# Kernel tuning notes

Measured on AMD Instinct MI355X. Metric: run time of the kernel, lower is better.

The kernel has to match this reference:

```python
"""Two-layer interleaved hybrid decoder trunk with adaLN conditioning.

Layer i uses token mixer (i mod 2): even layers use a chunked causal spatial-gating MLP
(gMLP SGU), odd layers use RWKV-7 time mixing. Each layer then applies a squared-ReLU MLP.
Every sub-layer is pre-RMSNorm (no affine) followed by adaLN shift/scale from silu(c), and its
output is multiplied by an adaLN gate before the residual add. A final RMSNorm with gain ends the trunk.

Inputs:  x (BATCH, SEQ, D_MODEL) float32, c (BATCH, D_MODEL) float32, plus parameters.
Output:  (BATCH, SEQ, D_MODEL)
"""
import jax, jax.numpy as jnp
from jax import lax

D_MODEL = 1024
BATCH = 16
SEQ = 4096
DEPTH = 2

N_MIXERS = 2
N_A = (DEPTH + 1) // 2
N_B = DEPTH // 2

CHUNK = 128
SGU_WIDTH = D_MODEL
SGU_GROUPS = 8
SGU_GROUP_DIM = SGU_WIDTH // SGU_GROUPS

RWKV_HEAD = 64
RWKV_HEADS = D_MODEL // RWKV_HEAD
DECAY_LORA = 64
AAA_LORA = 64
GATE_LORA = 160

D_FF = 4 * D_MODEL
N_MOD = 6

RMS_EPS = 1e-6
LN_EPS = 1e-5
GN_EPS = RWKV_HEAD * 1e-5
L2_EPS = 1e-12


def rms_norm(x):
    xf = x.astype(jnp.float32)
    y = xf * lax.rsqrt(jnp.mean(xf * xf, axis=-1, keepdims=True) + RMS_EPS)
    return y.astype(x.dtype)


def layer_norm(x, g, b):
    xf = x.astype(jnp.float32)
    mu = jnp.mean(xf, axis=-1, keepdims=True)
    var = jnp.mean(jnp.square(xf - mu), axis=-1, keepdims=True)
    y = (xf - mu) * lax.rsqrt(var + LN_EPS)
    return y.astype(x.dtype) * g + b


def modulate(h, shift, scale):
    return h * (1 + scale[:, None, :]) + shift[:, None, :]


def token_shift(x):
    return jnp.pad(x[:, :-1], ((0, 0), (1, 0), (0, 0)))


def sgu_mixer(h, w_in, ln_g, ln_b, w_s, b_s, w_out):
    """Chunked causal spatial gating: u * (W_s v + b) within 128-position chunks."""
    B, T, _ = h.shape
    uv = jax.nn.gelu(h @ w_in, approximate=False)
    u, v = jnp.split(uv, 2, axis=-1)
    v = layer_norm(v, ln_g, ln_b)
    vc = v.reshape(B, T // CHUNK, CHUNK, SGU_GROUPS, SGU_GROUP_DIM)
    mask = jnp.tril(jnp.ones((CHUNK, CHUNK), dtype=w_s.dtype))
    sv = jnp.einsum('gts,bcsgd->bctgd', w_s * mask, vc) + b_s.T[:, :, None]
    return (u * sv.reshape(B, T, SGU_WIDTH)) @ w_out


def wkv7_scan(r, w, k, v, a_, b_):
    """RWKV-7 state recurrence. All inputs (B, T, H, N).
    S_t = S_{t-1} diag(w_t) + (S_{t-1} a_t) b_t^T + v_t k_t^T ;  y_t = S_t r_t
    State S: (B, H, N_value, N_key)."""
    B, T, H, N = r.shape
    seq = tuple(jnp.swapaxes(z.astype(jnp.float32), 0, 1) for z in (r, w, k, v, a_, b_))

    def step(S, inp):
        r_t, w_t, k_t, v_t, a_t, b_t = inp
        sa = jnp.einsum('bhij,bhj->bhi', S, a_t)
        S = S * w_t[:, :, None, :] + sa[..., None] * b_t[:, :, None, :] + v_t[..., None] * k_t[:, :, None, :]
        y = jnp.einsum('bhij,bhj->bhi', S, r_t)
        return S, y

    S0 = jnp.zeros((B, H, N, N), jnp.float32)
    _, ys = lax.scan(step, S0, seq)
    return jnp.swapaxes(ys, 0, 1).astype(r.dtype)


def rwkv7_mixer(h, mu, w_in, w0, w1, w2, a0, a1, a2, g1, g2, k_k, k_a, r_k, ln_g, ln_b, w_out):
    """RWKV-7 time mixing (first RWKV layer of the trunk, so no value-residual mixing)."""
    B, T, D = h.shape
    H, N = RWKV_HEADS, RWKV_HEAD
    xx = token_shift(h) - h
    xr, xw, xk, xv, xa, xg = [h + xx * mu[i] for i in range(6)]
    rkv = jnp.einsum('nbtd,dne->nbte', jnp.stack([xr, xk, xv]), w_in.reshape(D, 3, D))
    r, k, v = rkv[0], rkv[1], rkv[2]
    w_log = -jax.nn.softplus(-(w0 + jnp.tanh(xw @ w1) @ w2)) - 0.5
    decay = jnp.exp(-jnp.exp(w_log))
    a = jax.nn.sigmoid(a0 + (xa @ a1) @ a2)
    g = jax.nn.sigmoid(xg @ g1) @ g2
    kk = (k * k_k).reshape(B, T, H, N)
    kkf = kk.astype(jnp.float32)
    kk = (kkf / jnp.maximum(jnp.sqrt(jnp.sum(kkf * kkf, axis=-1, keepdims=True)), L2_EPS)).astype(h.dtype)
    k = k * (1 + (a - 1) * k_a)
    rh = r.reshape(B, T, H, N)
    kh = k.reshape(B, T, H, N)
    vh = v.reshape(B, T, H, N)
    ah = a.reshape(B, T, H, N)
    y = wkv7_scan(rh, decay.reshape(B, T, H, N), kh, vh, -kk, kk * ah)
    yf = y.astype(jnp.float32)
    m = jnp.mean(yf, axis=-1, keepdims=True)
    var = jnp.mean(jnp.square(yf - m), axis=-1, keepdims=True)
    y = ((yf - m) * lax.rsqrt(var + GN_EPS)).astype(h.dtype).reshape(B, T, D) * ln_g + ln_b
    bonus = jnp.sum(rh * kh * r_k, axis=-1, keepdims=True) * vh
    y = y + bonus.reshape(B, T, D)
    return (y * g) @ w_out


def setup_inputs(seed: int = 0) -> dict:
    key = jax.random.key(seed)
    ks = iter(jax.random.split(key, 48))
    D = D_MODEL

    def nrm(shape, scale):
        return jax.random.normal(next(ks), shape, jnp.float32) * scale

    def unif(shape, lo, hi):
        return jax.random.uniform(next(ks), shape, jnp.float32, lo, hi)

    return {
        "x": nrm((BATCH, SEQ, D), 1.0),
        "c": nrm((BATCH, D), 1.0),
        "ada_w": nrm((DEPTH, D, N_MOD * D), 0.3 * D ** -0.5),
        "ada_b": nrm((DEPTH, N_MOD * D), 0.02),
        "mlp_w1": nrm((DEPTH, D, D_FF), D ** -0.5),
        "mlp_w2": nrm((DEPTH, D_FF, D), D_FF ** -0.5),
        "a_w_in": nrm((N_A, D, 2 * SGU_WIDTH), D ** -0.5),
        "a_ln_g": 1.0 + nrm((N_A, SGU_WIDTH), 0.02),
        "a_ln_b": nrm((N_A, SGU_WIDTH), 0.02),
        "a_w_s": nrm((N_A, SGU_GROUPS, CHUNK, CHUNK), CHUNK ** -0.5),
        "a_b_s": 1.0 + nrm((N_A, SGU_GROUPS, CHUNK), 0.02),
        "a_w_out": nrm((N_A, SGU_WIDTH, D), SGU_WIDTH ** -0.5),
        "b_mu": unif((N_B, 6, D), 0.0, 1.0),
        "b_w_in": nrm((N_B, D, 3 * D), D ** -0.5),
        "b_w0": unif((N_B, D), -7.0, -2.0),
        "b_w1": nrm((N_B, D, DECAY_LORA), D ** -0.5),
        "b_w2": nrm((N_B, DECAY_LORA, D), 0.1 * DECAY_LORA ** -0.5),
        "b_a0": nrm((N_B, D), 0.5),
        "b_a1": nrm((N_B, D, AAA_LORA), D ** -0.5),
        "b_a2": nrm((N_B, AAA_LORA, D), 0.5 * AAA_LORA ** -0.5),
        "b_g1": nrm((N_B, D, GATE_LORA), D ** -0.5),
        "b_g2": nrm((N_B, GATE_LORA, D), GATE_LORA ** -0.5),
        "b_k_k": 0.85 + nrm((N_B, D), 0.02),
        "b_k_a": 1.0 + nrm((N_B, D), 0.02),
        "b_r_k": -0.04 + nrm((N_B, RWKV_HEADS, RWKV_HEAD), 0.02),
        "b_ln_g": 1.0 + nrm((N_B, D), 0.02),
        "b_ln_b": nrm((N_B, D), 0.02),
        "b_w_out": nrm((N_B, D, D), D ** -0.5),
        "final_g": 1.0 + nrm((D,), 0.02),
    }


def reference(x, c, ada_w, ada_b, mlp_w1, mlp_w2,
              a_w_in, a_ln_g, a_ln_b, a_w_s, a_b_s, a_w_out,
              b_mu, b_w_in, b_w0, b_w1, b_w2, b_a0, b_a1, b_a2, b_g1, b_g2,
              b_k_k, b_k_a, b_r_k, b_ln_g, b_ln_b, b_w_out, final_g):
    cond = jax.nn.silu(c)
    for i in range(DEPTH):
        mod = cond @ ada_w[i] + ada_b[i]
        shift1, scale1, gate1, shift2, scale2, gate2 = jnp.split(mod, N_MOD, axis=-1)
        h = modulate(rms_norm(x), shift1, scale1)
        j = i // N_MIXERS
        if i % N_MIXERS == 0:
            mix = sgu_mixer(h, a_w_in[j], a_ln_g[j], a_ln_b[j], a_w_s[j], a_b_s[j], a_w_out[j])
        else:
            mix = rwkv7_mixer(h, b_mu[j], b_w_in[j], b_w0[j], b_w1[j], b_w2[j],
                              b_a0[j], b_a1[j], b_a2[j], b_g1[j], b_g2[j],
                              b_k_k[j], b_k_a[j], b_r_k[j], b_ln_g[j], b_ln_b[j], b_w_out[j])
        x = x + gate1[:, None, :] * mix
        h = modulate(rms_norm(x), shift2, scale2)
        ff = jnp.square(jax.nn.relu(h @ mlp_w1[i])) @ mlp_w2[i]
        x = x + gate2[:, None, :] * ff
    return rms_norm(x) * final_g
```

## Files before the change

kernel.hip:

```cpp
#include <hip/hip_runtime.h>
#include <hip/hip_cooperative_groups.h>
#include <cstdio>
#include <cstdint>
namespace cg = cooperative_groups;

#define LAS __attribute__((address_space(3)))
typedef unsigned short bf16_t;
typedef short bf16x8 __attribute__((ext_vector_type(8)));
typedef float f32x4 __attribute__((ext_vector_type(4)));
typedef float f32x2 __attribute__((ext_vector_type(2)));
typedef unsigned u32x4 __attribute__((ext_vector_type(4)));
typedef unsigned u32x2 __attribute__((ext_vector_type(2)));

constexpr int D = 1024, NB = 16, T = 4096, M = NB * T, FF = 4096, NMOD = 6;
constexpr int NTHREADS = 512, NWAVES = 8;

__device__ __forceinline__ int opaque_tid() { int t = threadIdx.x; asm volatile("" : "+v"(t)); return t; }
__device__ __forceinline__ unsigned cvt_pk_bf16(float lo, float hi) { unsigned r; asm volatile("v_cvt_pk_bf16_f32 %0, %1, %2" : "=v"(r) : "v"(lo), "v"(hi)); return r; }
__device__ __forceinline__ float bf_lo(unsigned u) { return __builtin_bit_cast(float, u << 16); }
__device__ __forceinline__ float bf_hi(unsigned u) { return __builtin_bit_cast(float, u & 0xffff0000u); }
__device__ __forceinline__ float sigmoidf_(float x) { return __builtin_amdgcn_rcpf(1.0f + __expf(-x)); }

namespace pg8 {
constexpr int BM = 256, BK = 64, HALF = 128, HTB = HALF * BK * 2, STAGE_BYTES = 8 * HTB, NXCD = 8, WGM = 8;
__host__ __device__ __forceinline__ int lds_byte(int r, int c) { const int st = (r >> 4) * 2 + (c >> 5), rr = r & 15, cc = c & 31, ob = rr * 64 + cc * 2; return st * 1024 + (ob ^ (((ob >> 9) & 1) << 5)); }
__host__ __device__ __forceinline__ void stage_rc(int b, int& R, int& C) { const int st = b / 1024, sb = b % 1024, swz = sb ^ (((sb >> 9) & 1) << 5); R = (st >> 1) * 16 + swz / 64; C = (st & 1) * 32 + (swz % 64) / 2; }
__host__ __device__ __forceinline__ int perm32(int rho) { const int n = rho >> 4, i = rho & 15; return 8 * (i >> 2) + 4 * n + (i & 3); }

struct Unit { int pm, pn; };
struct Gemm { const bf16_t* A; const bf16_t* Bt; int M, N, K; long asplit; };

struct StaticOrder {
    int nM, nN, nwg, G, c, rev;
    __device__ void init(int M_, int N_, int G_, int c_, int rev_ = 0) { nM = M_ / BM; nN = N_ / BM; nwg = nM * nN; G = G_; c = c_; rev = rev_; }
    __device__ bool next(int i, Unit& u) const {
        const long L = (long)i * G + c; if (L >= nwg) return false;
        int wgid = (int)L; { const int q = nwg / NXCD, r = nwg % NXCD, xcd = wgid % NXCD, off = wgid / NXCD; wgid = (xcd < r ? xcd * (q + 1) : r * (q + 1) + (xcd - r) * q) + off; }
        const int nig = WGM * nN, gid = wgid / nig, fm = gid * WGM, gsz = (nM - fm) < WGM ? (nM - fm) : WGM;
        u.pm = fm + ((wgid % nig) % gsz); u.pn = (wgid % nig) / gsz; if (rev) u.pm = nM - 1 - u.pm; return true;
    }
};

__device__ __forceinline__ f32x2 gelu_pk(f32x2 v) {
    const f32x2 av = __builtin_elementwise_abs(v), d = av * 0.2316418882f + 1.0f;
    f32x2 t; t.x = __builtin_amdgcn_rcpf(d.x); t.y = __builtin_amdgcn_rcpf(d.y);
    f32x2 q = t * 0.5307027145f + (-0.7265760135f); q = q * t + 0.7107068705f; q = q * t + (-0.142248368f); q = q * t + 0.127414796f; q = q * t;
    const f32x2 s = (v * v) * (-0.72134752044f);
    f32x2 e; e.x = __builtin_amdgcn_exp2f(s.x); e.y = __builtin_amdgcn_exp2f(s.y);
    const f32x2 m = v * (q * e), r = v - m;
    f32x2 o; o.x = v.x < 0.f ? m.x : r.x; o.y = v.y < 0.f ? m.y : r.y; return o;
}

template <int ACT  > struct EpiAct {
    static constexpr bool PERM = true;
    bf16_t* O; int ldc;
    __device__ __forceinline__ void operator()(const f32x4 (&acc)[2][2][4][2], const Unit& u, int wr, int wc, int fr, int fq) const {
        const int row0 = u.pm * BM + wr * 64 + fr; const int col0 = u.pn * BM + wc * 32 + 8 * fq;
#pragma unroll
        for (int ai = 0; ai < 2; ++ai)
#pragma unroll
            for (int m = 0; m < 4; ++m) { bf16_t* rowp = O + (size_t)(row0 + ai * HALF + m * 16) * ldc + col0;
#pragma unroll
                for (int bj = 0; bj < 2; ++bj) { f32x4 v0 = acc[ai][bj][m][0], v1 = acc[ai][bj][m][1];
                    if (ACT == 1) { f32x2 a = gelu_pk((f32x2){v0[0], v0[1]}), b = gelu_pk((f32x2){v0[2], v0[3]}), c = gelu_pk((f32x2){v1[0], v1[1]}), d = gelu_pk((f32x2){v1[2], v1[3]});
                        v0 = (f32x4){a.x, a.y, b.x, b.y}; v1 = (f32x4){c.x, c.y, d.x, d.y}; }
                    if (ACT == 2) {
#pragma unroll
                        for (int e = 0; e < 4; ++e) { float p = fmaxf(v0[e], 0.f), q = fmaxf(v1[e], 0.f); v0[e] = p * p; v1[e] = q * q; } }
                    u32x4 w; w.x = cvt_pk_bf16(v0[0], v0[1]); w.y = cvt_pk_bf16(v0[2], v0[3]); w.z = cvt_pk_bf16(v1[0], v1[1]); w.w = cvt_pk_bf16(v1[2], v1[3]);
                    *(u32x4*)(rowp + bj * HALF) = w; } }
    }
};
struct EpiRkvL {
    static constexpr bool PERM = true;
    bf16_t* R; size_t split_stride; bf16_t* L; int pn_off;
    __device__ __forceinline__ void operator()(const f32x4 (&acc)[2][2][4][2], const Unit& u0, int wr, int wc, int fr, int fq) const {
        Unit u = u0; u.pn += pn_off;
        const int row0 = u.pm * BM + wr * 64 + fr;
        bf16_t* base; int ldc, colt, mode;
        if (u.pn < 12) { base = R + (size_t)(u.pn >> 2) * split_stride; colt = (u.pn & 3) * BM; ldc = 1024; mode = 0; }
        else { base = L; colt = (u.pn - 12) * BM; ldc = 512; mode = (u.pn == 12) ? 1 : 2; }
        const int col0 = colt + wc * 32 + 8 * fq;
#pragma unroll
// ... 19 lines not shown
        const int mode = u.pn >> 2;
        const int row0 = u.pm * BM + wr * 64 + fr; const int col0 = (u.pn & 3) * BM + wc * 32 + 8 * fq;
        bf16_t *o0 = O0, *o1 = O1, *o2 = O2; const float *bw = w0, *ba = a0;
        asm volatile("" : "+s"(o0), "+s"(o1), "+s"(o2), "+s"(bw), "+s"(ba));
        bf16_t* base = (mode == 0) ? o0 : ((mode == 1) ? o1 : o2);
        const float* bias = (mode == 0) ? bw : ba;
#pragma unroll
        for (int bj = 0; bj < 2; ++bj) {
            f32x4 b0 = {0.f, 0.f, 0.f, 0.f}, b1 = {0.f, 0.f, 0.f, 0.f};
            if (mode != 2) { b0 = *(const f32x4*)(bias + col0 + bj * HALF); b1 = *(const f32x4*)(bias + col0 + bj * HALF + 4); }
#pragma unroll
            for (int ai = 0; ai < 2; ++ai)
#pragma unroll
                for (int m = 0; m < 4; ++m) { bf16_t* rowp = base + (size_t)(row0 + ai * HALF + m * 16) * 1024 + col0;
                    f32x4 v0 = acc[ai][bj][m][0] + b0, v1 = acc[ai][bj][m][1] + b1;
                    if (mode != 2) {
                        const float sc = (mode == 0) ? -0.87503988f : 1.0f;
#pragma unroll
                        for (int e = 0; e < 4; ++e) { v0[e] = sc * __builtin_amdgcn_rcpf(1.0f + __expf(-v0[e])); v1[e] = sc * __builtin_amdgcn_rcpf(1.0f + __expf(-v1[e])); } }
                    u32x4 w; w.x = cvt_pk_bf16(v0[0], v0[1]); w.y = cvt_pk_bf16(v0[2], v0[3]); w.z = cvt_pk_bf16(v1[0], v1[1]); w.w = cvt_pk_bf16(v1[2], v1[3]);
                    *(u32x4*)(rowp + bj * HALF) = w;
                    if (m & 1) asm volatile("" ::: "memory"); }
        }
    }
};
struct EpiRes {
    static constexpr bool PERM = false;
    const float* base; float* out; const float* gate;
    int gstride;
    __device__ __forceinline__ void operator()(const f32x4 (&acc)[2][2][4][2], const Unit& u, int wr, int wc, int fr, int fq) const {
        const int col0 = u.pn * BM + wc * 32 + 4 * fq;
        const float* gp = gate + (size_t)(u.pm >> 4) * gstride + col0;
        f32x4 gv[2][2];
#pragma unroll
        for (int bj = 0; bj < 2; ++bj)
#pragma unroll
            for (int n = 0; n < 2; ++n) gv[bj][n] = *(const f32x4*)(gp + bj * HALF + n * 16);
#pragma unroll
        for (int ai = 0; ai < 2; ++ai)
#pragma unroll
            for (int m = 0; m < 4; ++m) { const size_t off = (size_t)(u.pm * BM + ai * HALF + wr * 64 + m * 16 + fr) * 1024 + col0;
#pragma unroll
                for (int bj = 0; bj < 2; ++bj)
#pragma unroll
                    for (int n = 0; n < 2; ++n) { const f32x4 bs = *(const f32x4*)(base + off + bj * HALF + n * 16);
                        *(f32x4*)(out + off + bj * HALF + n * 16) = bs + gv[bj][n] * acc[ai][bj][m][n]; } }
    }
};

template <class Epi>
__device__ __forceinline__ void gemm_phase(LAS unsigned char* lds, const Gemm g, const StaticOrder& S, const Epi& E) {
    const int tid = opaque_tid(), wid = __builtin_amdgcn_readfirstlane(tid >> 6), lane = tid & 63, wr = wid >> 2, wc = wid & 3, fr = lane & 15, fq = lane >> 4;
    int K_ = g.K; asm volatile("" : "+s"(K_));
    const int K = K_, nt = K / BK, lda = K_;
    unsigned voffA[2], voffB[2];
#pragma unroll
    for (int i = 0; i < 2; ++i) { int R, C; stage_rc(tid * 16 + i * 8192, R, C); const int Rb = Epi::PERM ? ((R & ~31) + perm32(R & 31)) : R;
        voffA[i] = (unsigned)(R * lda + C) * 2u; voffB[i] = (unsigned)(Rb * K + C) * 2u; }
    const long kstep = (long)(BK * 2);
    const long hstepA = (long)HALF * lda * 2, hstepB = (long)HALF * K * 2, tstepB = 2 * hstepB;
    const unsigned ldsw = (unsigned)wid * 1024u;
    const int aoff = lds_byte(wr * 64 + fr, fq * 8), boff = lds_byte(wc * 32 + fr, fq * 8);
#define PG8_ABASE(u) ((const char*)g.A + ((long)((u).pn >> 2) * g.asplit + (long)(u).pm * BM * (long)lda) * 2)
#define PG8_APTR(base, kt) ((base) + (long)(kt) * kstep)
#define PG8_SA(b, h) (((b) * 2 + (h)) * HTB)
#define PG8_SB(b, h) ((4 + (b) * 2 + (h)) * HTB)
#define PG8_STAGE(bufoff, gbase, voff) do { _Pragma("unroll") for (int _i = 0; _i < 2; ++_i) \
        __builtin_amdgcn_global_load_lds((const unsigned*)((const char*)(gbase) + (voff)[_i]), (LAS unsigned*)(lds + (bufoff) + ldsw + _i * 8192), 16, 0, 0); } while (0)
#define PG8_LDA(dst, b, h) do { _Pragma("unroll") for (int m = 0; m < 4; ++m) _Pragma("unroll") for (int k = 0; k < 2; ++k) dst[m][k] = *(const LAS bf16x8*)(lds + PG8_SA(b, h) + aoff + m * 2048 + k * 1024); } while (0)
#define PG8_LDB(dst, b, h) do { _Pragma("unroll") for (int n = 0; n < 2; ++n) _Pragma("unroll") for (int k = 0; k < 2; ++k) dst[n][k] = *(const LAS bf16x8*)(lds + PG8_SB(b, h) + boff + n * 2048 + k * 1024); } while (0)
#define PG8_MMA(ai, bj, At, Bt) do { __builtin_amdgcn_s_setprio(1); _Pragma("unroll") for (int m = 0; m < 4; ++m) _Pragma("unroll") for (int n = 0; n < 2; ++n) _Pragma("unroll") for (int k = 0; k < 2; ++k) \
        acc[ai][bj][m][n] = __builtin_amdgcn_mfma_f32_16x16x32_bf16(Bt[n][k], At[m][k], acc[ai][bj][m][n], 0, 0, 0); __builtin_amdgcn_s_setprio(0); } while (0)
#define PG8_WAIT_V(n) asm volatile("s_waitcnt vmcnt(" #n ")" ::: "memory")
#define PG8_WAIT_L(n) asm volatile("s_waitcnt lgkmcnt(" #n ")" ::: "memory")
#define PG8_BAR __builtin_amdgcn_s_barrier()
#define PG8_SCHED __builtin_amdgcn_sched_barrier(0)
    Unit cur, nxt; int ui = 0;
    if (!S.next(0, cur)) return;
    f32x4 acc[2][2][4][2];
#pragma unroll
    for (int a = 0; a < 2; ++a)
#pragma unroll
        for (int b = 0; b < 2; ++b)
#pragma unroll
            for (int m = 0; m < 4; ++m)
#pragma unroll
                for (int n = 0; n < 2; ++n) acc[a][b][m][n] = (f32x4){0.f, 0.f, 0.f, 0.f};
    bf16x8 At[4][2], B0[2][2], B1[2][2];
    const char* cA = PG8_ABASE(cur); const char* cB = (const char*)g.Bt + (long)cur.pn * tstepB;
    PG8_STAGE(PG8_SB(0, 0), cB, voffB); PG8_STAGE(PG8_SB(0, 1), cB + hstepB, voffB); PG8_STAGE(PG8_SA(0, 0), cA, voffA); PG8_STAGE(PG8_SA(0, 1), cA + hstepA, voffA);
    if (wr == 1) PG8_BAR;
    PG8_WAIT_V(2); PG8_BAR;
    PG8_STAGE(PG8_SB(1, 0), cB + kstep, voffB); PG8_STAGE(PG8_SA(1, 0), cA + kstep, voffA); PG8_STAGE(PG8_SB(1, 1), cB + hstepB + kstep, voffB);
    PG8_WAIT_V(6); PG8_BAR;
    for (;;) {
        const bool has_next = S.next(ui + 1, nxt);
        const char* nA = has_next ? PG8_ABASE(nxt) : cA; const char* nB = has_next ? (const char*)g.Bt + (long)nxt.pn * tstepB : cB;
        for (int t = 0; t < nt; t += 2) {
            const bool last = (t == nt - 2);
            const char* a1 = PG8_APTR(cA, t + 1);
            const char* a2 = last ? nA : PG8_APTR(cA, t + 2); const char* b2 = last ? nB : cB + (long)(t + 2) * kstep;
            const char* a3 = a2 + kstep; const char* b3 = b2 + kstep;
            PG8_LDB(B0, 0, 0); PG8_LDB(B1, 0, 1); PG8_SCHED; PG8_LDA(At, 0, 0); PG8_STAGE(PG8_SA(1, 1), a1 + hstepA, voffA);
            PG8_WAIT_V(8); PG8_WAIT_L(0); PG8_BAR; PG8_MMA(0, 0, At, B0); PG8_MMA(0, 1, At, B1); PG8_BAR; PG8_SCHED;
            PG8_LDA(At, 0, 1); PG8_STAGE(PG8_SB(0, 0), b2, voffB); PG8_STAGE(PG8_SB(0, 1), b2 + hstepB, voffB); PG8_STAGE(PG8_SA(0, 0), a2, voffA);
            PG8_WAIT_V(8); PG8_WAIT_L(0); PG8_BAR; PG8_MMA(1, 0, At, B0); PG8_MMA(1, 1, At, B1); PG8_BAR; PG8_SCHED;
            PG8_LDB(B0, 1, 0); PG8_LDB(B1, 1, 1); PG8_SCHED; PG8_LDA(At, 1, 0); PG8_STAGE(PG8_SA(0, 1), a2 + hstepA, voffA);
            PG8_WAIT_V(8); PG8_WAIT_L(0); PG8_BAR; PG8_MMA(0, 0, At, B0); PG8_MMA(0, 1, At, B1); PG8_BAR; PG8_SCHED;
            PG8_LDA(At, 1, 1); PG8_STAGE(PG8_SB(1, 0), b3, voffB); PG8_STAGE(PG8_SB(1, 1), b3 + hstepB, voffB); PG8_STAGE(PG8_SA(1, 0), a3, voffA);
            PG8_WAIT_V(8); PG8_WAIT_L(0); PG8_BAR; PG8_MMA(1, 0, At, B0); PG8_MMA(1, 1, At, B1); PG8_BAR; PG8_SCHED;
        }
        if (wr == 0) PG8_BAR;
        E(acc, cur, wr, wc, fr, fq);
        if (!has_next) break;
#pragma unroll
        for (int a = 0; a < 2; ++a)
#pragma unroll
            for (int b = 0; b < 2; ++b)
#pragma unroll
                for (int m = 0; m < 4; ++m)
#pragma unroll
                    for (int n = 0; n < 2; ++n) acc[a][b][m][n] = (f32x4){0.f, 0.f, 0.f, 0.f};
        cur = nxt; cA = nA; cB = nB; ++ui;
        if (wr == 1) PG8_BAR;
    }
    PG8_WAIT_V(0);
    PG8_BAR;
#undef PG8_ABASE
#undef PG8_APTR
#undef PG8_SA
#undef PG8_SB
#undef PG8_STAGE
#undef PG8_LDA
#undef PG8_LDB
#undef PG8_MMA
#undef PG8_WAIT_V
#undef PG8_WAIT_L
#undef PG8_BAR
#undef PG8_SCHED
}
}

constexpr size_t MiB = 1u << 20;
constexpr size_t WS_MOD = 1 * MiB;
constexpr size_t WS_WIN0 = 2 * MiB;
constexpr size_t WS_WOUT0 = 6 * MiB;
constexpr size_t WS_W1 = 8 * MiB;
constexpr size_t WS_W2 = 24 * MiB;
constexpr size_t WS_WRKV = 40 * MiB;
constexpr size_t WS_WL1 = 46 * MiB;
constexpr size_t WS_WL2 = 48 * MiB;
constexpr size_t WS_WOUT1 = 51 * MiB;
constexpr size_t WS_WS = 53 * MiB;
constexpr size_t WS_H = 60 * MiB;
constexpr size_t WS_UV = 188 * MiB;
constexpr size_t WS_Z = 444 * MiB;
constexpr size_t WS_HID = 188 * MiB;
constexpr size_t WS_X3 = 60 * MiB;
constexpr size_t WS_H2 = 444 * MiB;
constexpr size_t WS_L = 956 * MiB;
constexpr size_t WS_R = 444 * MiB, WS_K = 572 * MiB, WS_V = 700 * MiB;
constexpr size_t WS_WE = 60 * MiB, WS_A = 188 * MiB, WS_G = 316 * MiB;
constexpr size_t WS_YG = 828 * MiB;
constexpr size_t WS_END = 1020 * MiB;
constexpr int LDS_BYTES = 147456;

struct Args {
    const float* in[29];
    float* out; unsigned char* ws;
    int lo, hi;
};

__device__ __forceinline__ float wave_sum(float v) {
#pragma unroll
    for (int o = 1; o < 64; o <<= 1) v += __shfl_xor(v, o);
    return v;
}
template <int CTRL> __device__ __forceinline__ float dppf(float v) { return __builtin_bit_cast(float, __builtin_amdgcn_update_dpp(0, __builtin_bit_cast(int, v), CTRL, 0xF, 0xF, true)); }
__device__ __forceinline__ float reduce16(float v) {
    v += dppf<0xB1>(v); v += dppf<0x4E>(v); v += dppf<0x141>(v); v += dppf<0x140>(v); return v;
}

#define XB_TMO      128
#define XB_XCNT(j)  (256  + 64 * (j))
#define XB_XSUB(j)  (1280 + 64 * (j))
#define XB_XGEN(j)  (2304 + 64 * (j))
#define XB_TOP      3328
#define XB_TOPGEN   3392
#define XCD_BAR_WORDS 3456
#define XB_SPIN_CAP (1u << 18)

__device__ __forceinline__ unsigned xb_ld(unsigned* p)              { return __hip_atomic_load(p, __ATOMIC_RELAXED, __HIP_MEMORY_SCOPE_AGENT); }
__device__ __forceinline__ unsigned xb_add(unsigned* p, unsigned v) { return __hip_atomic_fetch_add(p, v, __ATOMIC_RELAXED, __HIP_MEMORY_SCOPE_AGENT); }
__device__ __forceinline__ unsigned xb_xcc_id() { return (unsigned)__builtin_amdgcn_s_getreg((3 << 11) | 20) & 0xFu; }
#define XB_SPIN(cond, bar) do { unsigned _sp = 0; while (cond) { __builtin_amdgcn_s_sleep(1); \
    if ((++_sp & 255u) == 0u) { if (xb_ld(&(bar)[XB_TMO])) break; if (_sp > XB_SPIN_CAP) { atomicAdd(&(bar)[XB_TMO], 1u); break; } } } } while (0)

struct XcdBarrier {
    unsigned* bar; unsigned x;
    volatile LAS unsigned* st;
};

__device__ __forceinline__ XcdBarrier xcd_barrier_post(unsigned* bar, volatile LAS unsigned* st) {
    XcdBarrier b; b.bar = bar; b.x = xb_xcc_id(); b.st = st;
    if (threadIdx.x == 0) (void)xb_add(&bar[XB_XCNT(b.x)], 1u);
    return b;
}
__device__ __forceinline__ void xcd_barrier_complete(unsigned* bar, unsigned x, unsigned& nloc, unsigned& nx) {
    const unsigned G = gridDim.x * gridDim.y * gridDim.z;
    unsigned sum, cnt, mine, sp = 0u;
    for (;;) {
        sum = 0u; cnt = 0u; mine = 0u;
#pragma unroll
        for (unsigned j = 0; j < 16; ++j) { const unsigned c = xb_ld(&bar[XB_XCNT(j)]); sum += c; cnt += (c > 0u) ? 1u : 0u; mine = (j == x) ? c : mine; }
        if (sum == G) break;
        __builtin_amdgcn_s_sleep(1);
// ... 169 lines not shown
    for (int j = 0; j < 4; ++j) gg[j] = ((const f32x4*)g)[lane + 64 * j];
    for (int m0 = gw; m0 < M; m0 += NR * NGW) {
        f32x4 v[NR][4];
#pragma unroll
        for (int r = 0; r < NR; ++r) { const int m = (m0 + r * NGW < M ? m0 + r * NGW : m0); const f32x4* xr = (const f32x4*)(x + (size_t)m * D) + lane;
#pragma unroll
            for (int j = 0; j < 4; ++j) v[r][j] = xr[64 * j]; }
#pragma unroll
        for (int r = 0; r < NR; ++r) { const int m = m0 + r * NGW; if (m < M) {
            float s = 0.f;
#pragma unroll
            for (int j = 0; j < 4; ++j) s += (v[r][j].x * v[r][j].x + v[r][j].y * v[r][j].y) + (v[r][j].z * v[r][j].z + v[r][j].w * v[r][j].w);
            const float rstd = 1.0f / sqrtf(wave_sum(s) * (1.f / D) + 1e-6f);
            f32x4* xr = (f32x4*)(x + (size_t)m * D) + lane;
#pragma unroll
            for (int j = 0; j < 4; ++j) xr[64 * j] = v[r][j] * rstd * gg[j]; } }
    }
}
__device__ __forceinline__ void load_row(const float* x, size_t m, int lane, f32x4 (&v)[4]) {
    const f32x4* xr = (const f32x4*)(x + m * D) + lane;
#pragma unroll
    for (int j = 0; j < 4; ++j) v[j] = xr[64 * j];
}
__device__ __forceinline__ void finish_row(f32x4 (&h)[4], const f32x4 (&sh)[4], const f32x4 (&sc1)[4]) {
    float s = 0.f;
#pragma unroll
    for (int j = 0; j < 4; ++j) s += (h[j].x * h[j].x + h[j].y * h[j].y) + (h[j].z * h[j].z + h[j].w * h[j].w);
    const float rstd = 1.0f / sqrtf(wave_sum(s) * (1.f / D) + 1e-6f);
#pragma unroll
    for (int j = 0; j < 4; ++j) h[j] = h[j] * rstd * sc1[j] + sh[j];
}
__device__ __forceinline__ void phase_norm_shift(const float* x, const float* mod_shift, const float* mod_scale, const float* mu, bf16_t* X3, bf16_t* H2) {
    const int tid = opaque_tid(), lane = tid & 63, wave = tid >> 6;
    const int gw = blockIdx.x * NWAVES + wave, NGW = gridDim.x * NWAVES;
    f32x4 mr[4], mk[4], mv[4];
#pragma unroll
    for (int j = 0; j < 4; ++j) { mr[j] = ((const f32x4*)(mu + 0 * 1024))[lane + 64 * j]; mk[j] = ((const f32x4*)(mu + 2 * 1024))[lane + 64 * j]; mv[j] = ((const f32x4*)(mu + 3 * 1024))[lane + 64 * j]; }
    for (int blk = gw; blk < M / 32; blk += NGW) {
        const size_t m0 = (size_t)blk * 32; const int b = (int)(m0 >> 12);
        f32x4 sh[4], sc1[4];
#pragma unroll
        for (int j = 0; j < 4; ++j) { sh[j] = ((const f32x4*)(mod_shift + (size_t)b * 6144))[lane + 64 * j]; sc1[j] = ((const f32x4*)(mod_scale + (size_t)b * 6144))[lane + 64 * j] + 1.0f; }
        f32x4 hp[4], h[4], n1[4], n2[4];
        const bool first = (m0 & 4095) == 0;
        load_row(x, first ? m0 : m0 - 1, lane, hp); load_row(x, m0, lane, h); load_row(x, m0 + 1, lane, n1);
        finish_row(hp, sh, sc1);
        if (first) {
#pragma unroll
            for (int j = 0; j < 4; ++j) hp[j] = (f32x4){0.f, 0.f, 0.f, 0.f}; }
        for (int i = 0; i < 32; ++i) {
            const size_t m = m0 + i;
            load_row(x, (i + 2 < 32) ? m + 2 : m, lane, n2);
            finish_row(h, sh, sc1);
            u32x2* o2 = (u32x2*)(H2 + m * 2 * D) + lane;
            u32x2* or_ = (u32x2*)(X3 + m * D) + lane;
#pragma unroll
            for (int j = 0; j < 4; ++j) {
                const f32x4 d = hp[j] - h[j];
                const f32x4 xr = h[j] + d * mr[j], xk = h[j] + d * mk[j], xv = h[j] + d * mv[j];
                u32x2 w; w.x = cvt_pk_bf16(h[j].x, h[j].y); w.y = cvt_pk_bf16(h[j].z, h[j].w); o2[64 * j] = w;
                w.x = cvt_pk_bf16(hp[j].x, hp[j].y); w.y = cvt_pk_bf16(hp[j].z, hp[j].w); o2[64 * j + D / 4] = w;
                w.x = cvt_pk_bf16(xr.x, xr.y); w.y = cvt_pk_bf16(xr.z, xr.w); or_[64 * j] = w;
                w.x = cvt_pk_bf16(xk.x, xk.y); w.y = cvt_pk_bf16(xk.z, xk.w); or_[64 * j + (size_t)M * D / 4] = w;
                w.x = cvt_pk_bf16(xv.x, xv.y); w.y = cvt_pk_bf16(xv.z, xv.w); or_[64 * j + 2 * (size_t)M * D / 4] = w;
                hp[j] = h[j]; h[j] = n1[j]; n1[j] = n2[j];
            }
        }
    }
}

__device__ __forceinline__ void phase_sgu(const Args& a, LAS unsigned char* lds) {
    const int tid = opaque_tid(), lane = tid & 63, wave = tid >> 6, fr = lane & 15, fq = lane >> 4;
    const bf16_t* UV = (const bf16_t*)(a.ws + WS_UV); bf16_t* Z = (bf16_t*)(a.ws + WS_Z);
    const bf16_t* WSB = (const bf16_t*)(a.ws + WS_WS);
    const float* lng = a.in[7]; const float* lnb = a.in[8]; const float* bs = a.in[10];
    constexpr int RS = 272;
    LAS unsigned char* Wl = lds;
    LAS unsigned char* Vl = lds + 128 * RS;
    LAS f32x2* st = (LAS f32x2*)(lds + 2 * 128 * RS);
    const int wt = wave >> 2, wd = wave & 3;
    for (int tile_ = blockIdx.x; tile_ < M / 128; tile_ += gridDim.x) {
        const int tile = M / 128 - 1 - tile_;
        const size_t m0 = (size_t)tile * 128;
        for (int r = wave * 16; r < wave * 16 + 16; ++r) {
            const u32x4* p = (const u32x4*)(UV + (m0 + r) * 2048 + 1024) + lane;
            const u32x4 q0 = p[0], q1 = p[64];
            float f[16];
            f[0] = bf_lo(q0.x); f[1] = bf_hi(q0.x); f[2] = bf_lo(q0.y); f[3] = bf_hi(q0.y); f[4] = bf_lo(q0.z); f[5] = bf_hi(q0.z); f[6] = bf_lo(q0.w); f[7] = bf_hi(q0.w);
            f[8] = bf_lo(q1.x); f[9] = bf_hi(q1.x); f[10] = bf_lo(q1.y); f[11] = bf_hi(q1.y); f[12] = bf_lo(q1.z); f[13] = bf_hi(q1.z); f[14] = bf_lo(q1.w); f[15] = bf_hi(q1.w);
            float s = 0.f;
#pragma unroll
            for (int e = 0; e < 16; ++e) s += f[e];
            const float mean = wave_sum(s) * (1.f / 1024.f);
            float q = 0.f;
#pragma unroll
            for (int e = 0; e < 16; ++e) { const float d = f[e] - mean; q += d * d; }
            const float var = wave_sum(q) * (1.f / 1024.f);
            if (lane == 0) st[r] = (f32x2){mean, 1.0f / sqrtf(var + 1e-5f)};
        }
        __syncthreads();
        for (int g = 0; g < 8; ++g) {
            {
                const u32x4* src = (const u32x4*)(WSB + (size_t)g * 128 * 128);
#pragma unroll
                for (int i = 0; i < 4; ++i) { const int idx = tid + i * NTHREADS; const int t = idx >> 4, c = idx & 15;
                    *(LAS u32x4*)(Wl + t * RS + c * 16) = src[idx]; }
            }
            {
                const int sp = tid & 63, dq = tid >> 6, s0 = 2 * sp, d0 = dq * 16;
                const f32x2 st0 = st[s0], st1 = st[s0 + 1];
                const bf16_t* p0 = UV + (m0 + s0) * 2048 + 1024 + g * 128 + d0;
                const u32x4 a0 = *(const u32x4*)p0, a1 = *(const u32x4*)(p0 + 8), b0 = *(const u32x4*)(p0 + 2048), b1 = *(const u32x4*)(p0 + 2048 + 8);
                const unsigned ua[8] = {a0.x, a0.y, a0.z, a0.w, a1.x, a1.y, a1.z, a1.w}, ub[8] = {b0.x, b0.y, b0.z, b0.w, b1.x, b1.y, b1.z, b1.w};
                const float* gp = lng + g * 128 + d0; const float* bp = lnb + g * 128 + d0;
// ... 82 lines not shown
        const size_t base = ((size_t)b * T) * D + ch;
        f32x2 S0a = {0.f, 0.f}, S0b = {0.f, 0.f}, S1a = {0.f, 0.f}, S1b = {0.f, 0.f};
        size_t off = base + (size_t)ts * D;
        u32x2 pr = *(const u32x2*)(Rg + off), pk = *(const u32x2*)(Kg + off), pv = *(const u32x2*)(Vg + off);
        const int chn = h * 64 + ntile * 16 + fr;
        bf16x8 bw[2], ba[2], bg[5];
#pragma unroll
        for (int ks = 0; ks < 2; ++ks) { bw[ks] = *(const bf16x8*)(WL2 + (size_t)chn * 512 + ks * 32 + fq * 8); ba[ks] = *(const bf16x8*)(WL2 + (size_t)(1024 + chn) * 512 + 128 + ks * 32 + fq * 8); }
#pragma unroll
        for (int ks = 0; ks < 5; ++ks) bg[ks] = *(const bf16x8*)(WL2 + (size_t)(2048 + chn) * 512 + 256 + ks * 32 + fq * 8);
        const float w0c = a.in[14][chn], a0c = a.in[17][chn];
        bf16x8 aw[2], aa[2], ag[5];
#define LORA_LOAD(cc) do { const bf16_t* lrow = Lg + ((size_t)b * T + (size_t)(cc) * TC + stile * 16 + fr) * 512 + fq * 8; \
            _Pragma("unroll") for (int ks = 0; ks < 2; ++ks) { aw[ks] = *(const bf16x8*)(lrow + ks * 32); aa[ks] = *(const bf16x8*)(lrow + 128 + ks * 32); } \
            _Pragma("unroll") for (int ks = 0; ks < 5; ++ks) ag[ks] = *(const bf16x8*)(lrow + 256 + ks * 32); } while (0)
#define LORA_RUN() do { f32x4 cw = {0.f, 0.f, 0.f, 0.f}, ca = {0.f, 0.f, 0.f, 0.f}, cg_ = {0.f, 0.f, 0.f, 0.f}; \
            _Pragma("unroll") for (int ks = 0; ks < 2; ++ks) { cw = __builtin_amdgcn_mfma_f32_16x16x32_bf16(aw[ks], bw[ks], cw, 0, 0, 0); ca = __builtin_amdgcn_mfma_f32_16x16x32_bf16(aa[ks], ba[ks], ca, 0, 0, 0); } \
            _Pragma("unroll") for (int ks = 0; ks < 5; ++ks) cg_ = __builtin_amdgcn_mfma_f32_16x16x32_bf16(ag[ks], bg[ks], cg_, 0, 0, 0); \
            _Pragma("unroll") for (int e = 0; e < 4; ++e) { const int xi = (stile * 16 + 4 * fq + e) * XS + ntile * 16 + fr; \
                xb[xi] = __builtin_amdgcn_exp2f(-0.87503988f * __builtin_amdgcn_rcpf(1.0f + __expf(-(w0c + cw[e])))); \
                xb[TC * XS + xi] = __builtin_amdgcn_rcpf(1.0f + __expf(-(a0c + ca[e]))); \
                xb[2 * TC * XS + xi] = cg_[e]; } } while (0)
        LORA_LOAD(0); LORA_RUN();
        __syncthreads();
        u32x2 ypend = {0u, 0u};
        for (int c = 0; c < T / TC; ++c) {
            const f32x4 r4 = {bf_lo(pr.x), bf_hi(pr.x), bf_lo(pr.y), bf_hi(pr.y)};
            const f32x4 k4 = {bf_lo(pk.x), bf_hi(pk.x), bf_lo(pk.y), bf_hi(pk.y)};
            const f32x4 v4 = {bf_lo(pv.x), bf_hi(pv.x), bf_lo(pv.y), bf_hi(pv.y)};
            const f32x4 w4 = *(const LAS f32x4*)(xb + ts * XS + jg * 4), a4 = *(const LAS f32x4*)(xb + TC * XS + ts * XS + jg * 4), g4 = *(const LAS f32x4*)(xb + 2 * TC * XS + ts * XS + jg * 4);
            const f32x4 kkx = k4 * kk4;
            const float ss = reduce16((kkx.x * kkx.x + kkx.y * kkx.y) + (kkx.z * kkx.z + kkx.w * kkx.w));
            const float inv = __builtin_amdgcn_rsqf(fmaxf(ss, 1e-24f));
            const f32x4 kk = kkx * inv;
            const f32x4 kf = k4 * ((a4 - 1.0f) * ka4 + 1.0f);
            const f32x4 am = -kk, bm = kk * a4;
            const f32x4 rkr = r4 * kf * rk4;
            const float ct = reduce16((rkr.x + rkr.y) + (rkr.z + rkr.w));
            {
                LAS f32x4* o = (LAS f32x4*)(op + (ts * 16 + jg) * 20);
                o[0] = w4; o[1] = am; o[2] = bm; o[3] = kf; o[4] = r4;
                *(LAS f32x4*)(vb + ts * 64 + jg * 4) = v4;
            }
            __syncthreads();
            if (c > 0) *(u32x2*)(YG + base + (size_t)((c - 1) * TC + ts) * D) = ypend;
            if (c + 1 < T / TC) { off = base + (size_t)((c + 1) * TC + ts) * D;
                pr = *(const u32x2*)(Rg + off); pk = *(const u32x2*)(Kg + off); pv = *(const u32x2*)(Vg + off);
                LORA_LOAD(c + 1); }
            {
                const LAS float* obase = op + (lane & 15) * 20;
                const LAS float* vbase = vb + r0;
                f32x4 ow = *(const LAS f32x4*)(obase), oa = *(const LAS f32x4*)(obase + 4), ob = *(const LAS f32x4*)(obase + 8), ok = *(const LAS f32x4*)(obase + 12), orr = *(const LAS f32x4*)(obase + 16);
                f32x2 vv = *(const LAS f32x2*)(vbase);
#pragma unroll 4
                for (int s = 0; s < TC; ++s) {
                    const LAS float* o = obase + (s + 1) * 320;
                    const f32x4 now = *(const LAS f32x4*)(o), noa = *(const LAS f32x4*)(o + 4), nob = *(const LAS f32x4*)(o + 8), nok = *(const LAS f32x4*)(o + 12), norr = *(const LAS f32x4*)(o + 16);
                    const f32x2 nvv = *(const LAS f32x2*)(vbase + (s + 1) * 64);
                    const f32x2 p0 = pkfma_(S0b, HI2(oa), pkmul_(S0a, LO2(oa))), p1 = pkfma_(S1b, HI2(oa), pkmul_(S1a, LO2(oa)));
                    float sa0 = add_(p0.x, p0.y), sa1 = add_(p1.x, p1.y);
                    sa0 = reduce16(sa0); asm volatile("" : "+v"(sa0)); sa1 = reduce16(sa1);
                    const f32x2 sap = {sa0, sa1};
                    S0a = pkfma_lo_(vv, LO2(ok), pkfma_lo_(sap, LO2(ob), pkmul_(S0a, LO2(ow))));
                    S0b = pkfma_lo_(vv, HI2(ok), pkfma_lo_(sap, HI2(ob), pkmul_(S0b, HI2(ow))));
                    S1a = pkfma_hi_(vv, LO2(ok), pkfma_hi_(sap, LO2(ob), pkmul_(S1a, LO2(ow))));
                    S1b = pkfma_hi_(vv, HI2(ok), pkfma_hi_(sap, HI2(ob), pkmul_(S1b, HI2(ow))));
                    const f32x2 q0 = pkfma_(S0b, HI2(orr), pkmul_(S0a, LO2(orr))), q1 = pkfma_(S1b, HI2(orr), pkmul_(S1a, LO2(orr)));
                    float y0 = add_(q0.x, q0.y), y1 = add_(q1.x, q1.y);
                    y0 += dppf<0xB1>(y0); y1 += dppf<0xB1>(y1); y0 += dppf<0x4E>(y0); y1 += dppf<0x4E>(y1);
                    if ((lane & 3) == 0) *(LAS f32x2*)(yb + (s * 4 + ((lane >> 2) & 3)) * 64 + r0) = (f32x2){y0, y1};
                    ow = now; oa = noa; ob = nob; ok = nok; orr = norr; vv = nvv;
                }
            }
            __syncthreads();
            {
                const f32x4 y4 = (*(const LAS f32x4*)(yb + (ts * 4 + 0) * 64 + jg * 4) + *(const LAS f32x4*)(yb + (ts * 4 + 1) * 64 + jg * 4)) + (*(const LAS f32x4*)(yb + (ts * 4 + 2) * 64 + jg * 4) + *(const LAS f32x4*)(yb + (ts * 4 + 3) * 64 + jg * 4));
                const float mean = reduce16((y4.x + y4.y) + (y4.z + y4.w)) * (1.f / 64.f);
                const f32x4 d = y4 - mean;
                const float var = reduce16((d.x * d.x + d.y * d.y) + (d.z * d.z + d.w * d.w)) * (1.f / 64.f);
                const float rstd = __builtin_amdgcn_rsqf(var + 64e-5f);
                const f32x4 o = ((d * rstd) * lg4 + lb4 + v4 * ct) * g4;
                u32x2 w; w.x = cvt_pk_bf16(o.x, o.y); w.y = cvt_pk_bf16(o.z, o.w);
                ypend = w;
            }
            if (c + 1 < T / TC) LORA_RUN();
            __syncthreads();
        }
        *(u32x2*)(YG + base + (size_t)((T / TC - 1) * TC + ts) * D) = ypend;
#undef LORA_LOAD
#undef LORA_RUN
    }
}


#define SEAM() do { ++ph; if (lo < ph && ph < hi) { if (ph == 1) gsync(grid); else xcd_barrier(xbar); } } while (0)
#define RUN (lo <= ph && ph < hi)
template <int l> __device__ __forceinline__ void layer(const Args& a, LAS unsigned char* lds, cg::grid_group& grid, const XcdBarrier& xbar, int& ph, const int lo, const int hi) {
    unsigned char* ws = a.ws;
    const float* MOD = (const float*)(ws + WS_MOD);
    bf16_t* H = (bf16_t*)(ws + WS_H);
    const int G = gridDim.x, c = blockIdx.x;
    const float* mod = MOD + (size_t)l * 16 * 6144;
    const float* xin = (l == 0) ? a.in[0] : a.out;
    if (RUN) { if (l == 0) phase_weights(a, lds); if (l == 1) phase_norm_shift(xin, mod + 0 * 1024, mod + 1 * 1024, a.in[12], (bf16_t*)(ws + WS_X3), (bf16_t*)(ws + WS_H2)); else phase_norm_mod(xin, mod + 0 * 1024, mod + 1 * 1024, H, 0); }
    SEAM();
    if (l == 0) {
        if (RUN) { pg8::Gemm g{H, (const bf16_t*)(ws + WS_WIN0), M, 2048, 1024, 0}; pg8::StaticOrder S; S.init(M, 2048, G, c);
          pg8::EpiAct<1> E{(bf16_t*)(ws + WS_UV), 2048}; pg8::gemm_phase(lds, g, S, E); }
        SEAM();
        if (RUN) phase_sgu(a, lds);
        SEAM();
        if (RUN) { pg8::Gemm g{(const bf16_t*)(ws + WS_Z), (const bf16_t*)(ws + WS_WOUT0), M, 1024, 1024, 0}; pg8::StaticOrder S; S.init(M, 1024, G, c);
          pg8::EpiRes E{a.in[0], a.out, mod + 2 * 1024, 6144}; pg8::gemm_phase(lds, g, S, E); }
    } else {
        if (RUN) { pg8::Gemm g{(const bf16_t*)(ws + WS_H2), (const bf16_t*)(ws + WS_WL1), M, 512, 2048, 0}; pg8::StaticOrder S; S.init(M, 512, G, c, 1);
          pg8::EpiRkvL E{(bf16_t*)(ws + WS_R), (size_t)(WS_K - WS_R) / 2, (bf16_t*)(ws + WS_L), 12}; pg8::gemm_phase(lds, g, S, E); }
        SEAM();
        if (RUN) { pg8::Gemm g{(const bf16_t*)(ws + WS_X3), (const bf16_t*)(ws + WS_WRKV), M, 3072, 1024, (long)M * D}; pg8::StaticOrder S; S.init(M, 3072, G, c, 1);
          pg8::EpiRkvL E{(bf16_t*)(ws + WS_R), (size_t)(WS_K - WS_R) / 2, (bf16_t*)(ws + WS_L), 0}; pg8::gemm_phase(lds, g, S, E); }
        SEAM();
        if (RUN) phase_scan(a, lds);
        SEAM();
        if (RUN) { pg8::Gemm g{(const bf16_t*)(ws + WS_YG), (const bf16_t*)(ws + WS_WOUT1), M, 1024, 1024, 0}; pg8::StaticOrder S; S.init(M, 1024, G, c);
          pg8::EpiRes E{a.out, a.out, mod + 2 * 1024, 6144}; pg8::gemm_phase(lds, g, S, E); }
    }
    SEAM();
    if (RUN) phase_norm_mod(a.out, mod + 3 * 1024, mod + 4 * 1024, H, 0);
    SEAM();
    if (RUN) { pg8::Gemm g{H, (const bf16_t*)(ws + WS_W1 + (size_t)l * 4096 * 1024 * 2), M, 4096, 1024, 0}; pg8::StaticOrder S; S.init(M, 4096, G, c);
      pg8::EpiAct<2> E{(bf16_t*)(ws + WS_HID), 4096}; pg8::gemm_phase(lds, g, S, E); }
    SEAM();
    if (RUN) { pg8::Gemm g{(const bf16_t*)(ws + WS_HID), (const bf16_t*)(ws + WS_W2 + (size_t)l * 1024 * 4096 * 2), M, 1024, 4096, 0}; pg8::StaticOrder S; S.init(M, 1024, G, c, 1);
      pg8::EpiRes E{a.out, a.out, mod + 5 * 1024, 6144}; pg8::gemm_phase(lds, g, S, E); }
    SEAM();
}
constexpr int NPHASES = 17;

__global__ void __launch_bounds__(NTHREADS, 2) fwd_megakernel(Args a) {
    extern __shared__ __attribute__((aligned(16))) unsigned char lds_raw[];
    LAS unsigned char* lds = (LAS unsigned char*)lds_raw;
    cg::grid_group grid = cg::this_grid();
    const int lo = a.lo, hi = a.hi;
    int ph = 0;
    volatile LAS unsigned* bst = (volatile LAS unsigned*)(lds + 131072 + 512);
    if (threadIdx.x < 2) bst[threadIdx.x] = 0u;
    __syncthreads();
    XcdBarrier xbar; xbar.bar = (unsigned*)a.ws; xbar.x = 0; xbar.st = nullptr;
    if (hi - lo > 1) xbar = xcd_barrier_post((unsigned*)a.ws, bst);
    if (RUN) phase_prep(a, lds);
    SEAM();
    layer<0>(a, lds, grid, xbar, ph, lo, hi);
    layer<1>(a, lds, grid, xbar, ph, lo, hi);
    if (RUN) phase_final_norm(a.out, a.in[28]);
}
#ifndef N_LAUNCHES
#define N_LAUNCHES 1
#endif

extern "C" void kernel_launch(void* const* d_in, const int* in_sizes, int n_in, void* d_out, int out_size, void* d_ws, size_t ws_size, hipStream_t stream) {
    static int grid = 0;
    if (grid == 0) {
        if (n_in != 29 || out_size != M * D || ws_size < WS_END) { fprintf(stderr, "kernel_launch: unexpected problem: n_in %d out %d ws %zu (need %zu)\n", n_in, out_size, ws_size, (size_t)WS_END); grid = -1; return; }
        int dev = 0, cus = 0, per_cu = 0;
        hipGetDevice(&dev);
        hipDeviceGetAttribute(&cus, hipDeviceAttributeMultiprocessorCount, dev);
        if (hipFuncSetAttribute((const void*)fwd_megakernel, hipFuncAttributeMaxDynamicSharedMemorySize, LDS_BYTES) != hipSuccess) { fprintf(stderr, "kernel_launch: hipFuncSetAttribute failed\n"); grid = -1; return; }
        if (hipOccupancyMaxActiveBlocksPerMultiprocessor(&per_cu, (const void*)fwd_megakernel, NTHREADS, LDS_BYTES) != hipSuccess || per_cu < 1) { fprintf(stderr, "kernel_launch: occupancy query says %d blocks/CU\n", per_cu); per_cu = 1; }
        (void)hipGetLastError();
        grid = cus;
    }
    if (grid < 0) return;
    Args a{};
    for (int i = 0; i < 29; ++i) a.in[i] = (const float*)d_in[i];
    a.out = (float*)d_out; a.ws = (unsigned char*)d_ws;
    if (N_LAUNCHES == 1) {
        if (hipMemsetAsync(d_ws, 0, 16384, stream) != hipSuccess) { fprintf(stderr, "kernel_launch: memset of the barrier words failed\n"); return; }
        a.lo = 0; a.hi = NPHASES;
        void* args[] = {&a};
        hipError_t e = hipLaunchCooperativeKernel((const void*)fwd_megakernel, dim3(grid), dim3(NTHREADS), args, LDS_BYTES, stream);
        if (e != hipSuccess) fprintf(stderr, "kernel_launch: cooperative launch failed: %s (grid %d)\n", hipGetErrorString(e), grid);
    } else {
        for (int p = 0; p < NPHASES; ++p) { a.lo = p; a.hi = p + 1;
            hipLaunchKernelGGL(fwd_megakernel, dim3(grid), dim3(NTHREADS), LDS_BYTES, stream, a); }
    }
}
```

Before: 5.479 ms.

## Read token-shifted rows via offset addressing and merge RWKV projection GEMM phases

The norm-shift phase no longer writes a separate shifted copy of each row into H2. Instead the LoRA GEMM reads the previous row through a per-batch row offset on the A pointer, with one zero padding row per batch, which halves the H2 writes. The two RWKV projection GEMMs now run back to back without a grid barrier between them, and the workspace regions are rearranged to fit the new layout. The scan inner loop unroll also drops from 4 to 2; the new address arithmetic adds some risk.

```diff
diff --git a/kernel.hip b/kernel.hip
--- a/kernel.hip
+++ b/kernel.hip
@@ -28,7 +28,7 @@
 __host__ __device__ __forceinline__ int perm32(int rho) { const int n = rho >> 4, i = rho & 15; return 8 * (i >> 2) + 4 * n + (i & 3); }
 
 struct Unit { int pm, pn; };
-struct Gemm { const bf16_t* A; const bf16_t* Bt; int M, N, K; long asplit; };
+struct Gemm { const bf16_t* A; const bf16_t* Bt; int M, N, K; long asplit; int shift; };
 
 struct StaticOrder {
     int nM, nN, nwg, G, c, rev;
@@ -154,7 +154,9 @@
 __device__ __forceinline__ void gemm_phase(LAS unsigned char* lds, const Gemm g, const StaticOrder& S, const Epi& E) {
     const int tid = opaque_tid(), wid = __builtin_amdgcn_readfirstlane(tid >> 6), lane = tid & 63, wr = wid >> 2, wc = wid & 3, fr = lane & 15, fq = lane >> 4;
     int K_ = g.K; asm volatile("" : "+s"(K_));
-    const int K = K_, nt = K / BK, lda = K_;
+    const int K = K_, nt = K / BK, lda = g.shift ? (K_ >> 1) : K_;
+    const int ntA = g.shift ? (nt >> 1) : (1 << 30);
+    const long adj = g.shift ? ((long)lda * 2 + (long)ntA * (BK * 2)) : 0;
     unsigned voffA[2], voffB[2];
 #pragma unroll
     for (int i = 0; i < 2; ++i) { int R, C; stage_rc(tid * 16 + i * 8192, R, C); const int Rb = Epi::PERM ? ((R & ~31) + perm32(R & 31)) : R;
@@ -163,8 +165,8 @@
     const long hstepA = (long)HALF * lda * 2, hstepB = (long)HALF * K * 2, tstepB = 2 * hstepB;
     const unsigned ldsw = (unsigned)wid * 1024u;
     const int aoff = lds_byte(wr * 64 + fr, fq * 8), boff = lds_byte(wc * 32 + fr, fq * 8);
-#define PG8_ABASE(u) ((const char*)g.A + ((long)((u).pn >> 2) * g.asplit + (long)(u).pm * BM * (long)lda) * 2)
-#define PG8_APTR(base, kt) ((base) + (long)(kt) * kstep)
+#define PG8_ABASE(u) ((const char*)g.A + ((long)((u).pn >> 2) * g.asplit + ((long)(u).pm * BM + (g.shift ? ((u).pm >> 4) + 1 : 0)) * (long)lda) * 2)
+#define PG8_APTR(base, kt) ((base) + ((long)(kt) * kstep - (((kt) >= ntA) ? adj : 0)))
 #define PG8_SA(b, h) (((b) * 2 + (h)) * HTB)
 #define PG8_SB(b, h) ((4 + (b) * 2 + (h)) * HTB)
 #define PG8_STAGE(bufoff, gbase, voff) do { _Pragma("unroll") for (int _i = 0; _i < 2; ++_i) \
@@ -258,12 +260,12 @@
 constexpr size_t WS_UV = 188 * MiB;
 constexpr size_t WS_Z = 444 * MiB;
 constexpr size_t WS_HID = 188 * MiB;
-constexpr size_t WS_X3 = 60 * MiB;
-constexpr size_t WS_H2 = 444 * MiB;
-constexpr size_t WS_L = 956 * MiB;
-constexpr size_t WS_R = 444 * MiB, WS_K = 572 * MiB, WS_V = 700 * MiB;
+constexpr size_t WS_X3 = 54 * MiB;
+constexpr size_t WS_H2 = 438 * MiB;
+constexpr size_t WS_L = 952 * MiB;
+constexpr size_t WS_R = 567 * MiB, WS_K = 695 * MiB, WS_V = 823 * MiB;
 constexpr size_t WS_WE = 60 * MiB, WS_A = 188 * MiB, WS_G = 316 * MiB;
-constexpr size_t WS_YG = 828 * MiB;
+constexpr size_t WS_YG = 54 * MiB;
 constexpr size_t WS_END = 1020 * MiB;
 constexpr int LDS_BYTES = 147456;
 
@@ -539,14 +541,14 @@
             const size_t m = m0 + i;
             load_row(x, (i + 2 < 32) ? m + 2 : m, lane, n2);
             finish_row(h, sh, sc1);
-            u32x2* o2 = (u32x2*)(H2 + m * 2 * D) + lane;
+            u32x2* o2 = (u32x2*)(H2 + (m + b + 1) * D) + lane;
             u32x2* or_ = (u32x2*)(X3 + m * D) + lane;
 #pragma unroll
             for (int j = 0; j < 4; ++j) {
                 const f32x4 d = hp[j] - h[j];
                 const f32x4 xr = h[j] + d * mr[j], xk = h[j] + d * mk[j], xv = h[j] + d * mv[j];
                 u32x2 w; w.x = cvt_pk_bf16(h[j].x, h[j].y); w.y = cvt_pk_bf16(h[j].z, h[j].w); o2[64 * j] = w;
-                w.x = cvt_pk_bf16(hp[j].x, hp[j].y); w.y = cvt_pk_bf16(hp[j].z, hp[j].w); o2[64 * j + D / 4] = w;
+                if (first && i == 0) o2[64 * j - D / 4] = (u32x2){0u, 0u};
                 w.x = cvt_pk_bf16(xr.x, xr.y); w.y = cvt_pk_bf16(xr.z, xr.w); or_[64 * j] = w;
                 w.x = cvt_pk_bf16(xk.x, xk.y); w.y = cvt_pk_bf16(xk.z, xk.w); or_[64 * j + (size_t)M * D / 4] = w;
                 w.x = cvt_pk_bf16(xv.x, xv.y); w.y = cvt_pk_bf16(xv.z, xv.w); or_[64 * j + 2 * (size_t)M * D / 4] = w;
@@ -735,7 +737,7 @@
                 const LAS float* vbase = vb + r0;
                 f32x4 ow = *(const LAS f32x4*)(obase), oa = *(const LAS f32x4*)(obase + 4), ob = *(const LAS f32x4*)(obase + 8), ok = *(const LAS f32x4*)(obase + 12), orr = *(const LAS f32x4*)(obase + 16);
                 f32x2 vv = *(const LAS f32x2*)(vbase);
-#pragma unroll 4
+#pragma unroll 2
                 for (int s = 0; s < TC; ++s) {
                     const LAS float* o = obase + (s + 1) * 320;
                     const f32x4 now = *(const LAS f32x4*)(o), noa = *(const LAS f32x4*)(o + 4), nob = *(const LAS f32x4*)(o + 8), nok = *(const LAS f32x4*)(o + 12), norr = *(const LAS f32x4*)(o + 16);
@@ -788,36 +790,37 @@
     if (RUN) { if (l == 0) phase_weights(a, lds); if (l == 1) phase_norm_shift(xin, mod + 0 * 1024, mod + 1 * 1024, a.in[12], (bf16_t*)(ws + WS_X3), (bf16_t*)(ws + WS_H2)); else phase_norm_mod(xin, mod + 0 * 1024, mod + 1 * 1024, H, 0); }
     SEAM();
     if (l == 0) {
-        if (RUN) { pg8::Gemm g{H, (const bf16_t*)(ws + WS_WIN0), M, 2048, 1024, 0}; pg8::StaticOrder S; S.init(M, 2048, G, c);
+        if (RUN) { pg8::Gemm g{H, (const bf16_t*)(ws + WS_WIN0), M, 2048, 1024, 0, 0}; pg8::StaticOrder S; S.init(M, 2048, G, c);
           pg8::EpiAct<1> E{(bf16_t*)(ws + WS_UV), 2048}; pg8::gemm_phase(lds, g, S, E); }
         SEAM();
         if (RUN) phase_sgu(a, lds);
         SEAM();
-        if (RUN) { pg8::Gemm g{(const bf16_t*)(ws + WS_Z), (const bf16_t*)(ws + WS_WOUT0), M, 1024, 1024, 0}; pg8::StaticOrder S; S.init(M, 1024, G, c);
+        if (RUN) { pg8::Gemm g{(const bf16_t*)(ws + WS_Z), (const bf16_t*)(ws + WS_WOUT0), M, 1024, 1024, 0, 0}; pg8::StaticOrder S; S.init(M, 1024, G, c);
           pg8::EpiRes E{a.in[0], a.out, mod + 2 * 1024, 6144}; pg8::gemm_phase(lds, g, S, E); }
     } else {
-        if (RUN) { pg8::Gemm g{(const bf16_t*)(ws + WS_H2), (const bf16_t*)(ws + WS_WL1), M, 512, 2048, 0}; pg8::StaticOrder S; S.init(M, 512, G, c, 1);
-          pg8::EpiRkvL E{(bf16_t*)(ws + WS_R), (size_t)(WS_K - WS_R) / 2, (bf16_t*)(ws + WS_L), 12}; pg8::gemm_phase(lds, g, S, E); }
-        SEAM();
-        if (RUN) { pg8::Gemm g{(const bf16_t*)(ws + WS_X3), (const bf16_t*)(ws + WS_WRKV), M, 3072, 1024, (long)M * D}; pg8::StaticOrder S; S.init(M, 3072, G, c, 1);
-          pg8::EpiRkvL E{(bf16_t*)(ws + WS_R), (size_t)(WS_K - WS_R) / 2, (bf16_t*)(ws + WS_L), 0}; pg8::gemm_phase(lds, g, S, E); }
+        if (RUN) {
+          { pg8::Gemm g{(const bf16_t*)(ws + WS_H2), (const bf16_t*)(ws + WS_WL1), M, 512, 2048, 0, 1}; pg8::StaticOrder S; S.init(M, 512, G, c, 1);
+            pg8::EpiRkvL E{(bf16_t*)(ws + WS_R), (size_t)(WS_K - WS_R) / 2, (bf16_t*)(ws + WS_L), 12}; pg8::gemm_phase(lds, g, S, E); }
+          { pg8::Gemm g{(const bf16_t*)(ws + WS_X3), (const bf16_t*)(ws + WS_WRKV), M, 3072, 1024, (long)M * D, 0}; pg8::StaticOrder S; S.init(M, 3072, G, c, 1);
+            pg8::EpiRkvL E{(bf16_t*)(ws + WS_R), (size_t)(WS_K - WS_R) / 2, (bf16_t*)(ws + WS_L), 0}; pg8::gemm_phase(lds, g, S, E); }
+        }
         SEAM();
         if (RUN) phase_scan(a, lds);
         SEAM();
-        if (RUN) { pg8::Gemm g{(const bf16_t*)(ws + WS_YG), (const bf16_t*)(ws + WS_WOUT1), M, 1024, 1024, 0}; pg8::StaticOrder S; S.init(M, 1024, G, c);
+        if (RUN) { pg8::Gemm g{(const bf16_t*)(ws + WS_YG), (const bf16_t*)(ws + WS_WOUT1), M, 1024, 1024, 0, 0}; pg8::StaticOrder S; S.init(M, 1024, G, c);
           pg8::EpiRes E{a.out, a.out, mod + 2 * 1024, 6144}; pg8::gemm_phase(lds, g, S, E); }
     }
     SEAM();
     if (RUN) phase_norm_mod(a.out, mod + 3 * 1024, mod + 4 * 1024, H, 0);
     SEAM();
-    if (RUN) { pg8::Gemm g{H, (const bf16_t*)(ws + WS_W1 + (size_t)l * 4096 * 1024 * 2), M, 4096, 1024, 0}; pg8::StaticOrder S; S.init(M, 4096, G, c);
+    if (RUN) { pg8::Gemm g{H, (const bf16_t*)(ws + WS_W1 + (size_t)l * 4096 * 1024 * 2), M, 4096, 1024, 0, 0}; pg8::StaticOrder S; S.init(M, 4096, G, c);
       pg8::EpiAct<2> E{(bf16_t*)(ws + WS_HID), 4096}; pg8::gemm_phase(lds, g, S, E); }
     SEAM();
-    if (RUN) { pg8::Gemm g{(const bf16_t*)(ws + WS_HID), (const bf16_t*)(ws + WS_W2 + (size_t)l * 1024 * 4096 * 2), M, 1024, 4096, 0}; pg8::StaticOrder S; S.init(M, 1024, G, c, 1);
+    if (RUN) { pg8::Gemm g{(const bf16_t*)(ws + WS_HID), (const bf16_t*)(ws + WS_W2 + (size_t)l * 1024 * 4096 * 2), M, 1024, 4096, 0, 0}; pg8::StaticOrder S; S.init(M, 1024, G, c, 1);
       pg8::EpiRes E{a.out, a.out, mod + 5 * 1024, 6144}; pg8::gemm_phase(lds, g, S, E); }
     SEAM();
 }
-constexpr int NPHASES = 17;
+constexpr int NPHASES = 16;
 
 __global__ void __launch_bounds__(NTHREADS, 2) fwd_megakernel(Args a) {
     extern __shared__ __attribute__((aligned(16))) unsigned char lds_raw[];
```

Result: no change. 5.467 ms (-0.2%).
